# Kernel optimization log

Measured on AMD Instinct MI355X. Metric: run time of the kernel, lower is better.

Reference implementation:

```python
"""One layer of a hybrid autoregressive decoder trunk (macaron-Conformer / gMLP / memory cross-attention).

Per layer (pre-RMSNorm, plain residual adds):
  h = x + 1/2 * SwiGLU_1(RMSNorm(x))                     half-step FFN (before token mixing)
  n = RMSNorm(h);  P = n @ W_in + b_in                   single combined input projection, columns split as
      [A_glu_value | A_glu_gate | B_u | B_v | gate_A | gate_B]
      A: GLU -> causal depthwise conv (width 31) -> LayerNorm(channels) -> swish -> proj to D
      B: GELU -> split u,v -> LayerNorm(v) -> chunked (128) causal spatial gating u * (W_s v + b), 4 head groups -> proj to D
      merge: sigmoid(gate_A) * y_A + sigmoid(gate_B) * y_B  -> W_out
  h = h + merged
  h = h + CrossAttn(RMSNorm(h), RMSNorm_mem(mem))         4 heads over 256 memory tokens
  h = h + 1/2 * SwiGLU_2(RMSNorm(h))                     half-step FFN (after token mixing)
  y = RMSNorm_final(h)
Inputs: x (BATCH, SEQ, D_MODEL) f32, mem (BATCH, 256, D_MODEL) f32, per-layer params with leading DEPTH axis.
Output: (BATCH, SEQ, D_MODEL).
"""
import math
import jax, jax.numpy as jnp
from jax import lax

D_MODEL = 1024
BATCH = 2
SEQ = 16384
DEPTH = 1

N_MEM = 256
D_FF = 2816
D_CONV = D_MODEL
CONV_WIDTH = 31
D_SGU = D_MODEL
SGU_GROUPS = 4
CHUNK = 128
X_HEADS = 4
X_HEAD_DIM = D_MODEL // X_HEADS
D_IN = 2 * D_CONV + 2 * D_SGU + 2 * D_MODEL
EPS_RMS = 1e-6
EPS_LN = 1e-5


def rms_norm(x, g):
    xf = x.astype(jnp.float32)
    y = xf * lax.rsqrt(jnp.mean(xf * xf, axis=-1, keepdims=True) + EPS_RMS)
    return (y * g.astype(jnp.float32)).astype(x.dtype)


def layer_norm(x, g, b):
    xf = x.astype(jnp.float32)
    mu = jnp.mean(xf, axis=-1, keepdims=True)
    xc = xf - mu
    var = jnp.mean(xc * xc, axis=-1, keepdims=True)
    y = xc * lax.rsqrt(var + EPS_LN)
    return (y * g.astype(jnp.float32) + b.astype(jnp.float32)).astype(x.dtype)


def swiglu(x, w_gu, w_down):
    gu = x @ w_gu
    g, u = jnp.split(gu, 2, axis=-1)
    return (jax.nn.silu(g) * u) @ w_down


def causal_depthwise_conv(a, w, b):
    c = a.shape[-1]
    y = lax.conv_general_dilated(
        a, w.astype(a.dtype)[:, None, :],
        window_strides=(1,), padding=[(CONV_WIDTH - 1, 0)],
        dimension_numbers=("NWC", "WIO", "NWC"),
        feature_group_count=c)
    return y + b.astype(a.dtype)


def conformer_conv_branch(a_val, a_gate, conv_w, conv_b, ln_g, ln_b, w_a_out):
    a = a_val * jax.nn.sigmoid(a_gate)
    a = causal_depthwise_conv(a, conv_w, conv_b)
    a = jax.nn.silu(layer_norm(a, ln_g, ln_b))
    return a @ w_a_out


def spatial_gating_branch(u, v, ln_g, ln_b, sgu_w, sgu_b, w_b_out):
    bsz, s, _ = u.shape
    u = jax.nn.gelu(u)
    v = layer_norm(jax.nn.gelu(v), ln_g, ln_b)
    n_chunks = s // CHUNK
    gd = D_SGU // SGU_GROUPS
    vc = v.reshape(bsz, n_chunks, CHUNK, SGU_GROUPS, gd)
    mask = jnp.tril(jnp.ones((CHUNK, CHUNK), dtype=bool))
    w_s = jnp.where(mask[None], sgu_w, 0.0).astype(v.dtype)
    mixed = jnp.einsum("gts,bcsgd->bctgd", w_s, vc)
    mixed = mixed + jnp.transpose(sgu_b)[None, None, :, :, None].astype(v.dtype)
    out = u * mixed.reshape(bsz, s, D_SGU)
    return out @ w_b_out


def memory_cross_attention(xn, memn, w_q, w_kv, w_o):
    bsz, s, _ = xn.shape
    q = (xn @ w_q).reshape(bsz, s, X_HEADS, X_HEAD_DIM)
    kv = memn @ w_kv
    k, v = jnp.split(kv, 2, axis=-1)
    k = k.reshape(bsz, N_MEM, X_HEADS, X_HEAD_DIM)
    v = v.reshape(bsz, N_MEM, X_HEADS, X_HEAD_DIM)
    scores = jnp.einsum("bshd,bmhd->bhsm", q.astype(jnp.float32), k.astype(jnp.float32))
    p = jax.nn.softmax(scores * (1.0 / math.sqrt(X_HEAD_DIM)), axis=-1).astype(v.dtype)
    o = jnp.einsum("bhsm,bmhd->bshd", p, v).reshape(bsz, s, D_MODEL)
    return o @ w_o


def setup_inputs(seed: int = 0) -> dict:
    key = jax.random.key(seed)
    ks = jax.random.split(key, 32)

    def dense(k, shape, fan_in):
        return jax.random.normal(k, shape, jnp.float32) * (fan_in ** -0.5)

    def gain(k, shape):
        return 1.0 + 0.02 * jax.random.normal(k, shape, jnp.float32)

    def small(k, shape):
        return 0.02 * jax.random.normal(k, shape, jnp.float32)

    L = DEPTH
    return {
        "x": jax.random.normal(ks[0], (BATCH, SEQ, D_MODEL), jnp.float32),
        "mem": jax.random.normal(ks[1], (BATCH, N_MEM, D_MODEL), jnp.float32),
        "ffn1_norm": gain(ks[2], (L, D_MODEL)),
        "ffn1_w_gu": dense(ks[3], (L, D_MODEL, 2 * D_FF), D_MODEL),
        "ffn1_w_down": dense(ks[4], (L, D_FF, D_MODEL), D_FF),
        "mix_norm": gain(ks[5], (L, D_MODEL)),
        "w_in": dense(ks[6], (L, D_MODEL, D_IN), D_MODEL),
        "b_in": small(ks[7], (L, D_IN)),
        "conv_w": dense(ks[8], (L, CONV_WIDTH, D_CONV), CONV_WIDTH),
        "conv_b": small(ks[9], (L, D_CONV)),
        "conv_ln_g": gain(ks[10], (L, D_CONV)),
        "conv_ln_b": small(ks[11], (L, D_CONV)),
        "w_a_out": dense(ks[12], (L, D_CONV, D_MODEL), D_CONV),
        "sgu_ln_g": gain(ks[13], (L, D_SGU)),
        "sgu_ln_b": small(ks[14], (L, D_SGU)),
        "sgu_w": dense(ks[15], (L, SGU_GROUPS, CHUNK, CHUNK), CHUNK),
        "sgu_b": gain(ks[16], (L, SGU_GROUPS, CHUNK)),
        "w_b_out": dense(ks[17], (L, D_SGU, D_MODEL), D_SGU),
        "w_out": dense(ks[18], (L, D_MODEL, D_MODEL), D_MODEL),
        "xattn_norm": gain(ks[19], (L, D_MODEL)),
        "mem_norm": gain(ks[20], (L, D_MODEL)),
        "w_q": dense(ks[21], (L, D_MODEL, D_MODEL), D_MODEL),
        "w_kv": dense(ks[22], (L, D_MODEL, 2 * D_MODEL), D_MODEL),
        "w_o": dense(ks[23], (L, D_MODEL, D_MODEL), D_MODEL),
        "ffn2_norm": gain(ks[24], (L, D_MODEL)),
        "ffn2_w_gu": dense(ks[25], (L, D_MODEL, 2 * D_FF), D_MODEL),
        "ffn2_w_down": dense(ks[26], (L, D_FF, D_MODEL), D_FF),
        "final_norm": gain(ks[27], (D_MODEL,)),
    }


def reference(x, mem, ffn1_norm, ffn1_w_gu, ffn1_w_down, mix_norm, w_in, b_in,
              conv_w, conv_b, conv_ln_g, conv_ln_b, w_a_out,
              sgu_ln_g, sgu_ln_b, sgu_w, sgu_b, w_b_out, w_out,
              xattn_norm, mem_norm, w_q, w_kv, w_o,
              ffn2_norm, ffn2_w_gu, ffn2_w_down, final_norm):
    split_at = [D_CONV, 2 * D_CONV, 2 * D_CONV + D_SGU, 2 * D_CONV + 2 * D_SGU,
                2 * D_CONV + 2 * D_SGU + D_MODEL]
    h = x
    for l in range(DEPTH):
        h = h + 0.5 * swiglu(rms_norm(h, ffn1_norm[l]), ffn1_w_gu[l], ffn1_w_down[l])

        n = rms_norm(h, mix_norm[l])
        p = n @ w_in[l] + b_in[l]
        a_val, a_gate, b_u, b_v, g_a, g_b = jnp.split(p, split_at, axis=-1)
        y_a = conformer_conv_branch(a_val, a_gate, conv_w[l], conv_b[l],
                                    conv_ln_g[l], conv_ln_b[l], w_a_out[l])
        y_b = spatial_gating_branch(b_u, b_v, sgu_ln_g[l], sgu_ln_b[l],
                                    sgu_w[l], sgu_b[l], w_b_out[l])
        merged = jax.nn.sigmoid(g_a) * y_a + jax.nn.sigmoid(g_b) * y_b
        h = h + merged @ w_out[l]

        h = h + memory_cross_attention(rms_norm(h, xattn_norm[l]), rms_norm(mem, mem_norm[l]),
                                       w_q[l], w_kv[l], w_o[l])

        h = h + 0.5 * swiglu(rms_norm(h, ffn2_norm[l]), ffn2_w_gu[l], ffn2_w_down[l])
    return rms_norm(h, final_norm)
```

## Files before the change

### kernel.hip

```cpp
#include <hip/hip_runtime.h>
#include <hip/hip_cooperative_groups.h>
#include <cstdio>
namespace cg = cooperative_groups;

#include <cstring>
#include <utility>
namespace pg8 {
#define PG8_LAS __attribute__((address_space(3)))
typedef unsigned short bf16_t;
typedef short bf16x8 __attribute__((ext_vector_type(8)));
typedef float f32x4 __attribute__((ext_vector_type(4)));
typedef unsigned u32x4 __attribute__((ext_vector_type(4)));
constexpr int BM = 256, BK = 64, HALF = 128, HTB = HALF * BK * 2  , STAGE_BYTES = 8 * HTB, NXCD = 8, WGM = 8;

__host__ __device__ __forceinline__ int lds_byte(int r, int c) { const int st = (r >> 4) * 2 + (c >> 5), rr = r & 15, cc = c & 31, ob = rr * 64 + cc * 2; return st * 1024 + (ob ^ (((ob >> 9) & 1) << 5)); }
__host__ __device__ __forceinline__ void stage_rc(int b, int& R, int& C) { const int st = b / 1024, sb = b % 1024, swz = sb ^ (((sb >> 9) & 1) << 5); R = (st >> 1) * 16 + swz / 64; C = (st & 1) * 32 + (swz % 64) / 2; }
__host__ __device__ __forceinline__ int perm32(int rho) { const int n = rho >> 4, i = rho & 15; return 8 * (i >> 2) + 4 * n + (i & 3); }

struct Unit { int pm, pn; };
struct Gemm { const bf16_t* A; const bf16_t* Bt; int M, N, K; };

struct StaticOrder {
    int nM, nN, nwg, G, c;
    __host__ __device__ void init(int M, int N, int G_, int c_) { nM = M / BM; nN = N / BM; nwg = nM * nN; G = G_; c = c_; }
    __host__ __device__ bool next(int i, Unit& u) const {
        const long L = (long)i * G + c; if (L >= nwg) return false;
        int wgid = (int)L; { const int q = nwg / NXCD, r = nwg % NXCD, xcd = wgid % NXCD, off = wgid / NXCD; wgid = (xcd < r ? xcd * (q + 1) : r * (q + 1) + (xcd - r) * q) + off; }
        const int nig = WGM * nN, gid = wgid / nig, fm = gid * WGM, gsz = (nM - fm) < WGM ? (nM - fm) : WGM;
        u.pm = fm + ((wgid % nig) % gsz); u.pn = (wgid % nig) / gsz; return true;
    }
    __device__ __forceinline__ void a_ready(const Unit&) const {}
    __device__ __forceinline__ void done(const Unit&) const {}
};

template <class Epi, class Sched, bool ALIGN_EPI = false, bool SP2 = false>
__device__ __forceinline__ void gemm_phase(PG8_LAS unsigned char* lds, const Gemm g, const Sched& S, const Epi& E) {
    const int tid = threadIdx.x, wid = __builtin_amdgcn_readfirstlane(tid >> 6), lane = tid & 63, wr = wid >> 2, wc = wid & 3, fr = lane & 15, fq = lane >> 4;
    const int K = g.K, nt = K / BK;
    unsigned voffA[2], voffB[2];
#pragma unroll
    for (int i = 0; i < 2; ++i) { int R, C; stage_rc(tid * 16 + i * 8192, R, C); const int Rb = Epi::PERM ? ((R & ~31) + perm32(R & 31)) : R;
        voffA[i] = (unsigned)(R * K + C) * 2u; voffB[i] = (unsigned)(Rb * K + C) * 2u; }
    const size_t kstep = (size_t)(BK * 2);
    const size_t hstep = (size_t)HALF * K * 2;
    const size_t tstep = 2 * hstep;
    const unsigned ldsw = (unsigned)wid * 1024u;
    const int aoff = lds_byte(wr * 64 + fr, fq * 8), boff = lds_byte(wc * 32 + fr, fq * 8);
#define PG8_SA(b, h) (((b) * 2 + (h)) * HTB)
#define PG8_SB(b, h) ((4 + (b) * 2 + (h)) * HTB)
#define PG8_STAGE(bufoff, gbase, voff) do { _Pragma("unroll") for (int _i = 0; _i < 2; ++_i) \
        __builtin_amdgcn_global_load_lds((const unsigned*)((const char*)(gbase) + (voff)[_i]), (PG8_LAS unsigned*)(lds + (bufoff) + ldsw + _i * 8192), 16, 0, 0); } while (0)
#define PG8_LDA(dst, b, h) do { _Pragma("unroll") for (int m = 0; m < 4; ++m) _Pragma("unroll") for (int k = 0; k < 2; ++k) dst[m][k] = *(const PG8_LAS bf16x8*)(lds + PG8_SA(b, h) + aoff + m * 2048 + k * 1024); } while (0)
#define PG8_LDB(dst, b, h) do { _Pragma("unroll") for (int n = 0; n < 2; ++n) _Pragma("unroll") for (int k = 0; k < 2; ++k) dst[n][k] = *(const PG8_LAS bf16x8*)(lds + PG8_SB(b, h) + boff + n * 2048 + k * 1024); } while (0)
#define PG8_MMA(ai, bj, At, Bt) do { __builtin_amdgcn_s_setprio(1); _Pragma("unroll") for (int m = 0; m < 4; ++m) _Pragma("unroll") for (int n = 0; n < 2; ++n) _Pragma("unroll") for (int k = 0; k < 2; ++k) \
        acc[ai][bj][m][n] = __builtin_amdgcn_mfma_f32_16x16x32_bf16(Bt[n][k], At[m][k], acc[ai][bj][m][n], 0, 0, 0); __builtin_amdgcn_s_setprio(0); } while (0)
#define PG8_WAIT_V(n) asm volatile("s_waitcnt vmcnt(" #n ")" ::: "memory")
#define PG8_WAIT_L(n) asm volatile("s_waitcnt lgkmcnt(" #n ")" ::: "memory")
#define PG8_BAR __builtin_amdgcn_s_barrier()
#define PG8_SCHED __builtin_amdgcn_sched_barrier(0)
    Unit cur, nxt; int ui = 0;
    if (!S.next(0, cur)) return;
    f32x4 acc[2][2][4][2];
#pragma unroll
    for (int a = 0; a < 2; ++a)
#pragma unroll
        for (int b = 0; b < 2; ++b)
#pragma unroll
            for (int m = 0; m < 4; ++m)
#pragma unroll
                for (int n = 0; n < 2; ++n) acc[a][b][m][n] = (f32x4){0.f, 0.f, 0.f, 0.f};
    bf16x8 At[4][2], B0[2][2], B1[2][2];
    const char* cA = (const char*)g.A + (size_t)cur.pm * tstep; const char* cB = (const char*)g.Bt + (size_t)cur.pn * tstep;
    S.a_ready(cur);
    if constexpr (SP2) {
        PG8_STAGE(PG8_SB(0, 0), cB, voffB); PG8_STAGE(PG8_SB(0, 1), cB + hstep, voffB); PG8_STAGE(PG8_SA(0, 0), cA, voffA); PG8_STAGE(PG8_SA(0, 1), cA + hstep, voffA);
        if (wr == 1) PG8_BAR;
        PG8_WAIT_V(2); PG8_BAR;
        PG8_STAGE(PG8_SB(1, 0), cB + kstep, voffB); PG8_STAGE(PG8_SA(1, 0), cA + kstep, voffA); PG8_STAGE(PG8_SB(1, 1), cB + hstep + kstep, voffB);
        PG8_WAIT_V(6); PG8_BAR;
    } else {
        PG8_STAGE(PG8_SB(0, 0), cB, voffB); PG8_STAGE(PG8_SA(0, 0), cA, voffA); PG8_STAGE(PG8_SB(0, 1), cB + hstep, voffB); PG8_STAGE(PG8_SA(0, 1), cA + hstep, voffA);
        if (wr == 1) PG8_BAR;
        PG8_WAIT_V(4); PG8_BAR;
        PG8_STAGE(PG8_SB(1, 0), cB + kstep, voffB); PG8_STAGE(PG8_SA(1, 0), cA + kstep, voffA); PG8_STAGE(PG8_SB(1, 1), cB + hstep + kstep, voffB);
        PG8_WAIT_V(6); PG8_BAR;
    }
    for (;;) {
        const bool has_next = S.next(ui + 1, nxt);
        const char* nA = has_next ? (const char*)g.A + (size_t)nxt.pm * tstep : cA; const char* nB = has_next ? (const char*)g.Bt + (size_t)nxt.pn * tstep : cB;
        for (int t = 0; t < nt; t += 2) {
            const bool last = (t == nt - 2);
            const char* a1 = cA + (size_t)(t + 1) * kstep;
            const char* a2 = last ? nA : cA + (size_t)(t + 2) * kstep; const char* b2 = last ? nB : cB + (size_t)(t + 2) * kstep;
            const char* a3 = a2 + kstep; const char* b3 = b2 + kstep;
            if (last && has_next) S.a_ready(nxt);
            if constexpr (Epi::MIDK) { if (t == (nt >> 1)) E.mid(acc, cur, wr, wc, fr, fq); }
            if constexpr (SP2) {
            PG8_LDB(B0, 0, 0); PG8_LDB(B1, 0, 1); PG8_SCHED; PG8_LDA(At, 0, 0); PG8_STAGE(PG8_SA(1, 1), a1 + hstep, voffA);
            PG8_WAIT_V(8); PG8_WAIT_L(0); PG8_BAR; PG8_MMA(0, 0, At, B0); PG8_MMA(0, 1, At, B1); PG8_BAR; PG8_SCHED;
            PG8_LDA(At, 0, 1); PG8_STAGE(PG8_SB(0, 0), b2, voffB); PG8_STAGE(PG8_SB(0, 1), b2 + hstep, voffB); PG8_STAGE(PG8_SA(0, 0), a2, voffA);
            PG8_WAIT_V(8); PG8_WAIT_L(0); PG8_BAR; PG8_MMA(1, 0, At, B0); PG8_MMA(1, 1, At, B1); PG8_BAR; PG8_SCHED;
            PG8_LDB(B0, 1, 0); PG8_LDB(B1, 1, 1); PG8_SCHED; PG8_LDA(At, 1, 0); PG8_STAGE(PG8_SA(0, 1), a2 + hstep, voffA);
            PG8_WAIT_V(8); PG8_WAIT_L(0); PG8_BAR; PG8_MMA(0, 0, At, B0); PG8_MMA(0, 1, At, B1); PG8_BAR; PG8_SCHED;
            PG8_LDA(At, 1, 1); PG8_STAGE(PG8_SB(1, 0), b3, voffB); PG8_STAGE(PG8_SB(1, 1), b3 + hstep, voffB); PG8_STAGE(PG8_SA(1, 0), a3, voffA);
            PG8_WAIT_V(8); PG8_WAIT_L(0); PG8_BAR; PG8_MMA(1, 0, At, B0); PG8_MMA(1, 1, At, B1); PG8_BAR; PG8_SCHED;
            } else {
            PG8_LDB(B0, 0, 0); PG8_SCHED; PG8_LDA(At, 0, 0); PG8_STAGE(PG8_SA(1, 1), a1 + hstep, voffA);
            PG8_WAIT_L(8); PG8_BAR; PG8_WAIT_L(0); PG8_MMA(0, 0, At, B0); PG8_BAR; PG8_SCHED;
            PG8_LDB(B1, 0, 1); PG8_STAGE(PG8_SB(0, 0), b2, voffB);
            PG8_BAR; PG8_WAIT_L(0); PG8_MMA(0, 1, At, B1); PG8_BAR;
            PG8_LDA(At, 0, 1); PG8_STAGE(PG8_SA(0, 0), a2, voffA);
            PG8_BAR; PG8_WAIT_L(0); PG8_MMA(1, 0, At, B0); PG8_BAR; PG8_SCHED;
            PG8_STAGE(PG8_SB(0, 1), b2 + hstep, voffB);
            PG8_WAIT_V(6); PG8_BAR; PG8_MMA(1, 1, At, B1); PG8_BAR;
            PG8_LDB(B0, 1, 0); PG8_SCHED; PG8_LDA(At, 1, 0); PG8_STAGE(PG8_SA(0, 1), a2 + hstep, voffA);
            PG8_WAIT_L(8); PG8_BAR; PG8_WAIT_L(0); PG8_MMA(0, 0, At, B0); PG8_BAR; PG8_SCHED;
            PG8_LDB(B1, 1, 1); PG8_STAGE(PG8_SB(1, 0), b3, voffB);
            PG8_BAR; PG8_WAIT_L(0); PG8_MMA(0, 1, At, B1); PG8_BAR;
            PG8_LDA(At, 1, 1); PG8_STAGE(PG8_SA(1, 0), a3, voffA);
            PG8_BAR; PG8_WAIT_L(0); PG8_MMA(1, 0, At, B0); PG8_BAR; PG8_SCHED;
            PG8_STAGE(PG8_SB(1, 1), b3 + hstep, voffB);
            PG8_WAIT_V(6); PG8_BAR; PG8_MMA(1, 1, At, B1); PG8_BAR;
            }
        }
        if constexpr (ALIGN_EPI) { if (wr == 0) PG8_BAR; }
        if constexpr (!Epi::AFTER_DRAIN) { E(acc, cur, wr, wc, fr, fq); S.done(cur); }
        if (!has_next) break;
#pragma unroll
        for (int a = 0; a < 2; ++a)
#pragma unroll
            for (int b = 0; b < 2; ++b)
#pragma unroll
                for (int m = 0; m < 4; ++m)
#pragma unroll
                    for (int n = 0; n < 2; ++n) acc[a][b][m][n] = (f32x4){0.f, 0.f, 0.f, 0.f};
        cur = nxt; cA = nA; cB = nB; ++ui;
        if constexpr (ALIGN_EPI) { if (wr == 1) PG8_BAR; }
    }
    PG8_WAIT_V(0);
    if constexpr (!ALIGN_EPI) { if (wr == 0) PG8_BAR; }
    PG8_BAR;
    if constexpr (Epi::AFTER_DRAIN) { E.fused(acc, cur, wr, wc, fr, fq, lds, wid, lane); S.done(cur); }
#undef PG8_SA
#undef PG8_SB
#undef PG8_STAGE
#undef PG8_LDA
#undef PG8_LDB
#undef PG8_MMA
#undef PG8_WAIT_V
#undef PG8_WAIT_L
#undef PG8_BAR
#undef PG8_SCHED
}
}

using pg8::bf16_t; using pg8::bf16x8; using pg8::f32x4; using pg8::u32x4; using pg8::Unit;
#define LAS __attribute__((address_space(3)))
typedef unsigned u32x2 __attribute__((ext_vector_type(2)));
typedef float f32x2 __attribute__((ext_vector_type(2)));

constexpr int MTOK = 32768, DM = 1024, DFF = 2816, SEQ = 16384, NMEM = 256, DIN = 6144;
constexpr int NTHR = 512;
constexpr size_t MiB = 1024 * 1024;
constexpr size_t WS_W = 0;
constexpr size_t OW_GU1 = 0, OW_DN1 = OW_GU1 + (size_t)5632 * 1024 * 2, OW_IN = OW_DN1 + (size_t)1024 * 2816 * 2, OW_A = OW_IN + (size_t)6144 * 1024 * 2,
                 OW_B = OW_A + 2 * MiB, OW_OUT = OW_B + 2 * MiB, OW_Q = OW_OUT + 2 * MiB, OW_O = OW_Q + 2 * MiB, OW_KV = OW_O + 2 * MiB,
                 OW_GU2 = OW_KV + 4 * MiB, OW_DN2 = OW_GU2 + (size_t)5632 * 1024 * 2, OW_END = OW_DN2 + (size_t)1024 * 2816 * 2;
static_assert(OW_END <= 64 * MiB, "weights region");
constexpr size_t WS_HB = 64 * MiB;
constexpr size_t WS_R1 = 128 * MiB;
constexpr size_t SLOT = 64 * MiB;
constexpr size_t WS_SS = 448 * MiB;
constexpr size_t WS_VST = 450 * MiB;
constexpr size_t WS_KB = 454 * MiB;
constexpr size_t WS_VT = 455 * MiB;
constexpr size_t WS_MEMN = 456 * MiB;
constexpr size_t WS_END = 457 * MiB;
constexpr int LDS_BYTES = 256 * 528;

struct WDesc { const float* src; bf16_t* dst; const float* ksc; int K, Nsrc, Nout, mode; float csc; int ldd; };
struct Params {
    const float* in[28]; float* out; unsigned char* ws;
    WDesc wd[11];
    int ph_lo, ph_hi;
};

__device__ __forceinline__ unsigned pk2(float lo, float hi) { unsigned r; asm volatile("v_cvt_pk_bf16_f32 %0, %1, %2" : "=v"(r) : "v"(lo), "v"(hi)); return r; }
__device__ __forceinline__ float bflo(unsigned w) { return __uint_as_float(w << 16); }
__device__ __forceinline__ float bfhi(unsigned w) { return __uint_as_float(w & 0xffff0000u); }
__device__ __forceinline__ float fsigmoid(float x) { return __builtin_amdgcn_rcpf(1.0f + __expf(-x)); }
__device__ __forceinline__ float fsilu(float x) { return x * fsigmoid(x); }
__device__ __forceinline__ float fgelu(float x) { return x * fsigmoid(1.5957691216057308f * (x + 0.044715f * x * x * x)); }
__device__ __forceinline__ float row_rs(const float* ss, int row) {
    const f32x4* p = (const f32x4*)(ss + (size_t)row * 16);
    const f32x4 a = p[0], b = p[1], c = p[2], d = p[3];
    const float s = ((a[0] + a[1]) + (a[2] + a[3])) + ((b[0] + b[1]) + (b[2] + b[3])) + ((c[0] + c[1]) + (c[2] + c[3])) + ((d[0] + d[1]) + (d[2] + d[3]));
    return rsqrtf(s * (1.0f / 1024.0f) + 1e-6f);
}
__device__ __forceinline__ float xor16_32_sum(float v) { v += __shfl_xor(v, 16); v += __shfl_xor(v, 32); return v; }

struct EpiSwiglu {
    static constexpr bool PERM = true, AFTER_DRAIN = false, MIDK = false;
    bf16_t* out; const float* ss;
    __device__ __forceinline__ void operator()(const f32x4 (&acc)[2][2][4][2], const Unit& u, int wr, int wc, int fr, int fq) const {
        const int row0 = u.pm * 256 + wr * 64 + fr, col0 = u.pn * 128 + wc * 32 + 8 * fq;
#pragma unroll
        for (int ai = 0; ai < 2; ++ai)
#pragma unroll
            for (int m = 0; m < 4; ++m) {
                const int row = row0 + ai * 128 + m * 16; const float r = row_rs(ss, row);
                u32x4 w;
#pragma unroll
                for (int n = 0; n < 2; ++n)
#pragma unroll
                    for (int jj = 0; jj < 2; ++jj) {
                        const float g0 = r * acc[ai][0][m][n][2 * jj], g1 = r * acc[ai][0][m][n][2 * jj + 1];
                        const float u0 = r * acc[ai][1][m][n][2 * jj], u1 = r * acc[ai][1][m][n][2 * jj + 1];
                        w[n * 2 + jj] = pk2(fsilu(g0) * u0, fsilu(g1) * u1);
                    }
                *(u32x4*)(out + (size_t)row * DFF + col0) = w;
            }
    }
};
struct EpiRes {
    static constexpr bool PERM = true, AFTER_DRAIN = false, MIDK = false;
    bf16_t* h; float* ss; float scale;
    __device__ __forceinline__ void operator()(const f32x4 (&acc)[2][2][4][2], const Unit& u, int wr, int wc, int fr, int fq) const {
        const int row0 = u.pm * 256 + wr * 64 + fr, col0 = u.pn * 256 + wc * 32 + 8 * fq;
#pragma unroll
        for (int ai = 0; ai < 2; ++ai)
#pragma unroll
            for (int m = 0; m < 4; ++m) {
                const int row = row0 + ai * 128 + m * 16; float sq = 0.f;
#pragma unroll
                for (int bj = 0; bj < 2; ++bj) {
                    const size_t o = (size_t)row * DM + col0 + bj * 128;
                    const u32x4 x = *(const u32x4*)(h + o);
                    f32x4 x0, x1; x0[0] = bflo(x[0]); x0[1] = bfhi(x[0]); x0[2] = bflo(x[1]); x0[3] = bfhi(x[1]); x1[0] = bflo(x[2]); x1[1] = bfhi(x[2]); x1[2] = bflo(x[3]); x1[3] = bfhi(x[3]);
                    const f32x4 v0 = x0 + scale * acc[ai][bj][m][0], v1 = x1 + scale * acc[ai][bj][m][1];
                    sq += (v0[0] * v0[0] + v0[1] * v0[1]) + (v0[2] * v0[2] + v0[3] * v0[3]) + (v1[0] * v1[0] + v1[1] * v1[1]) + (v1[2] * v1[2] + v1[3] * v1[3]);
                    u32x4 w; w[0] = pk2(v0[0], v0[1]); w[1] = pk2(v0[2], v0[3]); w[2] = pk2(v1[0], v1[1]); w[3] = pk2(v1[2], v1[3]); *(u32x4*)(h + o) = w;
                }
                sq = xor16_32_sum(sq);
                if (fq == 0) ss[(size_t)row * 16 + u.pn * 4 + wc] = sq;
            }
    }
};
struct EpiWin {
    static constexpr bool PERM = true, AFTER_DRAIN = false, MIDK = false;
    const float* ss; const float* bias; bf16_t* a_out; bf16_t* g_out; float* vst; bf16_t* xr;
    __device__ __forceinline__ void operator()(const f32x4 (&acc)[2][2][4][2], const Unit& u, int wr, int wc, int fr, int fq) const {
        const int row0 = u.pm * 256 + wr * 64 + fr; const int pn = u.pn;
        if (pn < 8) {
            const int col0 = pn * 128 + wc * 32 + 8 * fq;
            const f32x4 bv0 = *(const f32x4*)(bias + col0), bv1 = *(const f32x4*)(bias + col0 + 4), bg0 = *(const f32x4*)(bias + 1024 + col0), bg1 = *(const f32x4*)(bias + 1024 + col0 + 4);
#pragma unroll
            for (int ai = 0; ai < 2; ++ai)
#pragma unroll
                for (int m = 0; m < 4; ++m) {
                    const int row = row0 + ai * 128 + m * 16; const float r = row_rs(ss, row);
                    const f32x4 v0 = r * acc[ai][0][m][0] + bv0, v1 = r * acc[ai][0][m][1] + bv1, g0 = r * acc[ai][1][m][0] + bg0, g1 = r * acc[ai][1][m][1] + bg1;
                    u32x4 w;
                    w[0] = pk2(v0[0] * fsigmoid(g0[0]), v0[1] * fsigmoid(g0[1])); w[1] = pk2(v0[2] * fsigmoid(g0[2]), v0[3] * fsigmoid(g0[3]));
                    w[2] = pk2(v1[0] * fsigmoid(g1[0]), v1[1] * fsigmoid(g1[1])); w[3] = pk2(v1[2] * fsigmoid(g1[2]), v1[3] * fsigmoid(g1[3]));
                    *(u32x4*)(a_out + (size_t)row * DM + col0) = w;
                }
        } else {
            const int idx = (pn - 8) >> 2; const int cb = ((pn - 8) & 3) * 256 + wc * 32 + 8 * fq;
            bf16_t* ob = idx == 0 ? xr : g_out + (size_t)idx * MTOK * DM; const int ldo = idx == 0 ? 2 * DM : DM;
            f32x4 b[2][2];
#pragma unroll
            for (int bj = 0; bj < 2; ++bj) { b[bj][0] = *(const f32x4*)(bias + 2048 + idx * 1024 + cb + bj * 128); b[bj][1] = *(const f32x4*)(bias + 2048 + idx * 1024 + cb + bj * 128 + 4); }
#pragma unroll
            for (int ai = 0; ai < 2; ++ai)
#pragma unroll
                for (int m = 0; m < 4; ++m) {
                    const int row = row0 + ai * 128 + m * 16; const float r = row_rs(ss, row);
                    float s1 = 0.f, s2 = 0.f;
#pragma unroll
                    for (int bj = 0; bj < 2; ++bj) {
                        f32x4 v0 = r * acc[ai][bj][m][0] + b[bj][0], v1 = r * acc[ai][bj][m][1] + b[bj][1];
                        if (idx < 2) {
#pragma unroll
                            for (int j = 0; j < 4; ++j) { v0[j] = fgelu(v0[j]); v1[j] = fgelu(v1[j]); }
                        } else {
#pragma unroll
                            for (int j = 0; j < 4; ++j) { v0[j] = fsigmoid(v0[j]); v1[j] = fsigmoid(v1[j]); }
                        }
                        s1 += (v0[0] + v0[1]) + (v0[2] + v0[3]) + (v1[0] + v1[1]) + (v1[2] + v1[3]);
                        s2 += (v0[0] * v0[0] + v0[1] * v0[1]) + (v0[2] * v0[2] + v0[3] * v0[3]) + (v1[0] * v1[0] + v1[1] * v1[1]) + (v1[2] * v1[2] + v1[3] * v1[3]);
                        u32x4 w; w[0] = pk2(v0[0], v0[1]); w[1] = pk2(v0[2], v0[3]); w[2] = pk2(v1[0], v1[1]); w[3] = pk2(v1[2], v1[3]);
                        *(u32x4*)(ob + (size_t)row * ldo + cb + bj * 128) = w;
                    }
                    if (idx == 1) {
                        s1 = xor16_32_sum(s1); s2 = xor16_32_sum(s2);
                        if (fq == 0) { f32x2 st; st[0] = s1; st[1] = s2; *(f32x2*)(vst + ((size_t)row * 16 + (pn - 12) * 4 + wc) * 2) = st; }
                    }
                }
        }
    }
};
struct EpiDual {
    static constexpr bool PERM = true, AFTER_DRAIN = false, MIDK = true;
    const bf16_t* sga; const bf16_t* sgb; bf16_t* ob;
    __device__ __forceinline__ void mid(f32x4 (&acc)[2][2][4][2], const Unit& u, int wr, int wc, int fr, int fq) const {
        int row0 = u.pm * 256 + wr * 64 + fr; const int col0 = u.pn * 256 + wc * 32 + 8 * fq;
        asm volatile("" : "+v"(row0));
#pragma unroll
        for (int ai = 0; ai < 2; ++ai)
#pragma unroll
            for (int m = 0; m < 4; ++m)
#pragma unroll
                for (int bj = 0; bj < 2; ++bj) {
                    const size_t o = (size_t)(row0 + ai * 128 + m * 16) * DM + col0 + bj * 128;
                    const u32x4 ga = *(const u32x4*)(sga + o), gb = *(const u32x4*)(sgb + o);
#pragma unroll
                    for (int e = 0; e < 4; ++e) {
                        const float r0 = bflo(ga[e]) * __builtin_amdgcn_rcpf(bflo(gb[e])), r1 = bfhi(ga[e]) * __builtin_amdgcn_rcpf(bfhi(gb[e]));
                        acc[ai][bj][m][e >> 1][(e & 1) * 2] *= r0; acc[ai][bj][m][e >> 1][(e & 1) * 2 + 1] *= r1;
                    }
                    if (bj == 1 && (m & 1)) __builtin_amdgcn_sched_barrier(0);
                }
    }
    __device__ __forceinline__ void operator()(const f32x4 (&acc)[2][2][4][2], const Unit& u, int wr, int wc, int fr, int fq) const {
        const int row0 = u.pm * 256 + wr * 64 + fr, col0 = u.pn * 256 + wc * 32 + 8 * fq;
#pragma unroll
        for (int ai = 0; ai < 2; ++ai)
#pragma unroll
            for (int m = 0; m < 4; ++m)
#pragma unroll
                for (int bj = 0; bj < 2; ++bj) {
// ... 253 lines not shown
                const float* sp = sw + ((size_t)g * 128 + t) * 128 + s8;
                const f32x4 x0 = *(const f32x4*)sp, x1 = *(const f32x4*)(sp + 4);
                float f[8] = {x0[0], x0[1], x0[2], x0[3], x1[0], x1[1], x1[2], x1[3]};
#pragma unroll
                for (int j = 0; j < 8; ++j) if (s8 + j > t) f[j] = 0.f;
                u32x4 o; o[0] = pk2(f[0], f[1]); o[1] = pk2(f[2], f[3]); o[2] = pk2(f[4], f[5]); o[3] = pk2(f[6], f[7]);
                *(LAS u32x4*)(Wl + t * 272 + s8 * 2) = o;
            }
        }
        if (tid < 128) {
            const f32x4* p = (const f32x4*)(vst + (size_t)(c * 128 + tid) * 32);
            float s1 = 0.f, s2 = 0.f;
#pragma unroll
            for (int q = 0; q < 8; ++q) { const f32x4 x = p[q]; s1 += x[0] + x[2]; s2 += x[1] + x[3]; }
            const float mean = s1 * (1.0f / 1024.0f), var = s2 * (1.0f / 1024.0f) - mean * mean;
            stat[tid * 2] = mean; stat[tid * 2 + 1] = rsqrtf(var + 1e-5f);
        }
        __syncthreads();
#pragma unroll
        for (int i = 0; i < 8; ++i) {
            const int e = tid + NTHR * i, s = e >> 5, c8 = (e & 31) * 8;
            const u32x4 raw = *(const u32x4*)(gv + (size_t)(c * 128 + s) * DM + g * 256 + c8);
            const float mean = stat[s * 2], rstd = stat[s * 2 + 1];
            const f32x4 g0 = *(const f32x4*)(lng + g * 256 + c8), g1 = *(const f32x4*)(lng + g * 256 + c8 + 4), b0 = *(const f32x4*)(lnb + g * 256 + c8), b1 = *(const f32x4*)(lnb + g * 256 + c8 + 4);
            float f[8] = {bflo(raw[0]), bfhi(raw[0]), bflo(raw[1]), bfhi(raw[1]), bflo(raw[2]), bfhi(raw[2]), bflo(raw[3]), bfhi(raw[3])};
#pragma unroll
            for (int j = 0; j < 4; ++j) { f[j] = (f[j] - mean) * rstd * g0[j] + b0[j]; f[4 + j] = (f[4 + j] - mean) * rstd * g1[j] + b1[j]; }
            u32x2 o0, o1; o0[0] = pk2(f[0], f[1]); o0[1] = pk2(f[2], f[3]); o1[0] = pk2(f[4], f[5]); o1[1] = pk2(f[6], f[7]);
            *(LAS u32x2*)(Vl + s * 520 + c8 * 2) = o0; *(LAS u32x2*)(Vl + s * 520 + c8 * 2 + 8) = o1;
        }
        __syncthreads();
        f32x4 acc[2][8];
#pragma unroll
        for (int db = 0; db < 2; ++db)
#pragma unroll
            for (int tb = 0; tb < 8; ++tb) acc[db][tb] = (f32x4){0.f, 0.f, 0.f, 0.f};
#pragma unroll
        for (int ks = 0; ks < 4; ++ks) {
            bf16x8 vf[2];
#pragma unroll
            for (int db = 0; db < 2; ++db)
#pragma unroll
                for (int e = 0; e < 8; ++e) vf[db][e] = *(const LAS short*)(Vl + (32 * ks + 8 * fq + e) * 520 + (32 * wave + 16 * db + fr) * 2);
#pragma unroll
            for (int tb = 0; tb < 8; ++tb) {
                if (16 * tb + 15 >= 32 * ks) {
                    const bf16x8 wf = *(const LAS bf16x8*)(Wl + (16 * tb + fr) * 272 + (32 * ks + 8 * fq) * 2);
#pragma unroll
                    for (int db = 0; db < 2; ++db) acc[db][tb] = __builtin_amdgcn_mfma_f32_16x16x32_bf16(vf[db], wf, acc[db][tb], 0, 0, 0);
                }
            }
        }
#pragma unroll
        for (int tb = 0; tb < 8; ++tb) {
            const int t = 16 * tb + fr; const size_t row = (size_t)c * 128 + t; const float bias = sbias[g * 128 + t];
#pragma unroll
            for (int db = 0; db < 2; ++db) {
                const size_t o = row * (2 * DM) + g * 256 + 32 * wave + 16 * db + 4 * fq;
                const u32x2 uu = *(const u32x2*)(xr + o);
                u32x2 w; w[0] = pk2(bflo(uu[0]) * (acc[db][tb][0] + bias), bfhi(uu[0]) * (acc[db][tb][1] + bias)); w[1] = pk2(bflo(uu[1]) * (acc[db][tb][2] + bias), bfhi(uu[1]) * (acc[db][tb][3] + bias));
                *(u32x2*)(xr + o) = w;
            }
        }
    }
    __syncthreads();
}

__device__ void attn_phase(unsigned char* lds_g, const Params& P) {
    LAS unsigned char* lds = (LAS unsigned char*)lds_g;
    const int tid = threadIdx.x, lane = tid & 63, wave = tid >> 6, fr = lane & 15, fq = lane >> 4, G = gridDim.x;
    const bf16_t* q = (const bf16_t*)(P.ws + WS_R1 + 3 * SLOT); bf16_t* o = (bf16_t*)(P.ws + WS_R1 + 4 * SLOT);
    const bf16_t* Kb = (const bf16_t*)(P.ws + WS_KB); const bf16_t* Vt = (const bf16_t*)(P.ws + WS_VT);
    for (int u = blockIdx.x; u < 512; u += G) {
        const int bh = u >> 6, qb = u & 63, b = bh >> 2, h = bh & 3;
        const size_t rowq = (size_t)b * SEQ + qb * 256 + wave * 32 + fr;
        __syncthreads();
#pragma unroll
        for (int i = 0; i < 16; ++i) {
            const int e = tid + NTHR * i, r = e >> 5, cc = e & 31;
            *(LAS u32x4*)(lds + r * 528 + cc * 16) = *(const u32x4*)(Kb + ((size_t)bh * 256 + r) * 256 + cc * 8);
        }
        const bf16_t* qp = q + rowq * DM + h * 256 + fq * 8;
        bf16x8 qn0 = *(const bf16x8*)qp, qn1 = *(const bf16x8*)(qp + 16 * DM);
        __syncthreads();
        f32x4 S[16][2];
#pragma unroll
        for (int kb = 0; kb < 16; ++kb) { S[kb][0] = (f32x4){0.f, 0.f, 0.f, 0.f}; S[kb][1] = (f32x4){0.f, 0.f, 0.f, 0.f}; }
#pragma unroll 1
        for (int ks = 0; ks < 8; ++ks) {
            const bf16x8 q0 = qn0, q1 = qn1;
            const int kn = ks < 7 ? ks + 1 : 7;
            qn0 = *(const bf16x8*)(qp + kn * 32); qn1 = *(const bf16x8*)(qp + 16 * DM + kn * 32);
            const LAS unsigned char* kp = lds + fr * 528 + (32 * ks + 8 * fq) * 2;
#pragma unroll
            for (int kb = 0; kb < 16; ++kb) {
                const bf16x8 kf = *(const LAS bf16x8*)(kp + kb * 16 * 528);
                S[kb][0] = __builtin_amdgcn_mfma_f32_16x16x32_bf16(kf, q0, S[kb][0], 0, 0, 0);
                S[kb][1] = __builtin_amdgcn_mfma_f32_16x16x32_bf16(kf, q1, S[kb][1], 0, 0, 0);
                if ((kb & 3) == 3) __builtin_amdgcn_sched_barrier(0);
            }
        }
        float inv[2];
#pragma unroll
        for (int nb = 0; nb < 2; ++nb) {
            float mx = -3.0e38f;
#pragma unroll
            for (int kb = 0; kb < 16; ++kb) mx = fmaxf(fmaxf(fmaxf(S[kb][nb][0], S[kb][nb][1]), fmaxf(S[kb][nb][2], S[kb][nb][3])), mx);
            mx = fmaxf(mx, __shfl_xor(mx, 16)); mx = fmaxf(mx, __shfl_xor(mx, 32));
            float sum = 0.f;
#pragma unroll
            for (int kb = 0; kb < 16; ++kb)
#pragma unroll
                for (int j = 0; j < 4; ++j) { const float p = __expf(S[kb][nb][j] - mx); S[kb][nb][j] = p; sum += p; }
            sum = xor16_32_sum(sum);
            inv[nb] = 1.0f / sum;
        }
        bf16x8 pf[8][2];
#pragma unroll
        for (int c = 0; c < 8; ++c)
#pragma unroll
            for (int nb = 0; nb < 2; ++nb) {
                u32x4 w; w[0] = pk2(S[2 * c][nb][0], S[2 * c][nb][1]); w[1] = pk2(S[2 * c][nb][2], S[2 * c][nb][3]); w[2] = pk2(S[2 * c + 1][nb][0], S[2 * c + 1][nb][1]); w[3] = pk2(S[2 * c + 1][nb][2], S[2 * c + 1][nb][3]);
                pf[c][nb] = __builtin_bit_cast(bf16x8, w);
            }
        __syncthreads();
        __builtin_amdgcn_sched_barrier(0);
#pragma unroll
        for (int i = 0; i < 16; ++i) {
            const int e = tid + NTHR * i, r = e >> 5, cc = e & 31;
            *(LAS u32x4*)(lds + r * 528 + cc * 16) = *(const u32x4*)(Vt + ((size_t)bh * 256 + r) * 256 + cc * 8);
        }
        __syncthreads();
#pragma unroll 1
        for (int dq = 0; dq < 4; ++dq) {
            const LAS unsigned char* vp = lds + (64 * dq + fr) * 528 + 16 * fq;
            f32x4 O[4][2];
#pragma unroll
            for (int db = 0; db < 4; ++db) { O[db][0] = (f32x4){0.f, 0.f, 0.f, 0.f}; O[db][1] = (f32x4){0.f, 0.f, 0.f, 0.f}; }
#pragma unroll
            for (int db = 0; db < 4; ++db)
#pragma unroll
                for (int c = 0; c < 8; ++c) {
                    const bf16x8 vf = *(const LAS bf16x8*)(vp + db * 16 * 528 + c * 64);
                    O[db][0] = __builtin_amdgcn_mfma_f32_16x16x32_bf16(vf, pf[c][0], O[db][0], 0, 0, 0);
                    O[db][1] = __builtin_amdgcn_mfma_f32_16x16x32_bf16(vf, pf[c][1], O[db][1], 0, 0, 0);
                }
#pragma unroll
            for (int nb = 0; nb < 2; ++nb)
#pragma unroll
                for (int db = 0; db < 4; ++db) {
                    u32x2 w; w[0] = pk2(O[db][nb][0] * inv[nb], O[db][nb][1] * inv[nb]); w[1] = pk2(O[db][nb][2] * inv[nb], O[db][nb][3] * inv[nb]);
                    *(u32x2*)(o + (rowq + nb * 16) * DM + h * 256 + 64 * dq + 16 * db + 4 * fq) = w;
                }
        }
    }
    __syncthreads();
}

template <class Epi> __device__ __forceinline__ void run_gemm(unsigned char* lds, const bf16_t* A, const bf16_t* Bt, int M, int N, int K, const Epi& E) {
    pg8::Gemm g{A, Bt, M, N, K}; pg8::StaticOrder S; S.init(M, N, (int)gridDim.x, (int)blockIdx.x);
    pg8::gemm_phase<Epi, pg8::StaticOrder, true, true>((PG8_LAS unsigned char*)lds, g, S, E);
}

__global__ void __launch_bounds__(NTHR, 2) mega_fwd(Params P) {
    extern __shared__ __attribute__((aligned(16))) unsigned char lds[];
    cg::grid_group grid = cg::this_grid();
    const int lo = P.ph_lo, hi = P.ph_hi;
    unsigned char* ws = P.ws;
    bf16_t* W = (bf16_t*)(ws + WS_W);
    bf16_t* HB = (bf16_t*)(ws + WS_HB);
    bf16_t* S0 = (bf16_t*)(ws + WS_R1), *S1 = (bf16_t*)(ws + WS_R1 + SLOT), *S3 = (bf16_t*)(ws + WS_R1 + 3 * SLOT), *S4 = (bf16_t*)(ws + WS_R1 + 4 * SLOT);
    bf16_t* X = (bf16_t*)P.out;
    float* SS = (float*)(ws + WS_SS); float* VST = (float*)(ws + WS_VST);
#ifndef PHMASK
#define PHMASK 0x1fff
#endif
#define IN(k) (((PHMASK >> (k)) & 1) && lo <= (k) && (k) < hi)
#define SEAM(k) do { if (IN(k) && IN((k) + 1)) grid.sync(); } while (0)
    if (IN(0)) prep_phase(lds, P);
    SEAM(0);
    if (IN(1)) {
        kv_phase(lds, P);
        run_gemm(lds, HB, (const bf16_t*)((unsigned char*)W + OW_GU1), MTOK, 2 * DFF, DM, EpiSwiglu{S0, SS});
    }
    SEAM(1);
    if (IN(2)) run_gemm(lds, S0, (const bf16_t*)((unsigned char*)W + OW_DN1), MTOK, DM, DFF, EpiRes{HB, SS, 0.5f});
    SEAM(2);
    if (IN(3)) run_gemm(lds, HB, (const bf16_t*)((unsigned char*)W + OW_IN), MTOK, DIN, DM, EpiWin{SS, P.in[7], S0, S1, VST, X + DM});
    SEAM(3);
    if (IN(4)) { conv_phase(lds, P); sgu_phase(lds, P); }
    SEAM(4);
    if (IN(5)) run_gemm(lds, X, (const bf16_t*)((unsigned char*)W + OW_A), MTOK, DM, 2 * DM, EpiDual{S3, S4, S1});
    SEAM(5);
    if (IN(6)) run_gemm(lds, S1, (const bf16_t*)((unsigned char*)W + OW_OUT), MTOK, DM, DM, EpiRes{HB, SS, 1.0f});
    SEAM(6);
    if (IN(7)) run_gemm(lds, HB, (const bf16_t*)((unsigned char*)W + OW_Q), MTOK, DM, DM, EpiGate<2>{nullptr, nullptr, S3, SS});
    SEAM(7);
    if (IN(8)) attn_phase(lds, P);
    SEAM(8);
    if (IN(9)) run_gemm(lds, S4, (const bf16_t*)((unsigned char*)W + OW_O), MTOK, DM, DM, EpiRes{HB, SS, 1.0f});
    SEAM(9);
    if (IN(10)) run_gemm(lds, HB, (const bf16_t*)((unsigned char*)W + OW_GU2), MTOK, 2 * DFF, DM, EpiSwiglu{S0, SS});
    SEAM(10);
    if (IN(11)) run_gemm(lds, S0, (const bf16_t*)((unsigned char*)W + OW_DN2), MTOK, DM, DFF, EpiRes{HB, SS, 0.5f});
    SEAM(11);
    if (IN(12)) final_phase(P);
#undef IN
#undef SEAM
}
constexpr int NPHASE = 13;

#ifndef DBL
#define DBL 0
#endif
#ifndef N_LAUNCH_PER_PHASE
#define N_LAUNCH_PER_PHASE 0
#endif

extern "C" void kernel_launch(void* const* d_in, const int* in_sizes, int n_in, void* d_out, int out_size, void* d_ws, size_t ws_size, hipStream_t stream) {
    static int grid_blocks = 0;
    if (!grid_blocks) {
        int dev = 0, cus = 0, per_cu = 0;
        hipGetDevice(&dev);
        hipDeviceGetAttribute(&cus, hipDeviceAttributeMultiprocessorCount, dev);
        hipFuncSetAttribute((const void*)mega_fwd, hipFuncAttributeMaxDynamicSharedMemorySize, LDS_BYTES);
        hipOccupancyMaxActiveBlocksPerMultiprocessor(&per_cu, (const void*)mega_fwd, NTHR, LDS_BYTES);
        if (per_cu < 1) { fprintf(stderr, "occupancy query says %d blocks/CU\n", per_cu); per_cu = 1; }
        grid_blocks = cus * per_cu;
        if (ws_size < WS_END || n_in != 28) fprintf(stderr, "unexpected ws_size %zu / n_in %d\n", ws_size, n_in);
    }
    Params p;
    memset(&p, 0, sizeof(p));
    for (int i = 0; i < 28; ++i) p.in[i] = (const float*)d_in[i];
    p.out = (float*)d_out; p.ws = (unsigned char*)d_ws;
    unsigned char* W = (unsigned char*)d_ws + WS_W;
    auto setw = [&](int i, int src, size_t off, int K, int Nsrc, int Nout, int mode, int ksc, float csc) {
        p.wd[i].src = (const float*)d_in[src]; p.wd[i].dst = (bf16_t*)(W + off); p.wd[i].ksc = ksc >= 0 ? (const float*)d_in[ksc] : nullptr;
        p.wd[i].K = K; p.wd[i].Nsrc = Nsrc; p.wd[i].Nout = Nout; p.wd[i].mode = mode; p.wd[i].csc = csc; p.wd[i].ldd = K; };
    setw(0, 3, OW_GU1, 1024, 5632, 5632, 1, 2, 1.0f);
    setw(1, 4, OW_DN1, 2816, 1024, 1024, 0, -1, 1.0f);
    setw(2, 6, OW_IN, 1024, 6144, 6144, 2, 5, 1.0f);
    setw(3, 12, OW_A, 1024, 1024, 1024, 0, -1, 1.0f);
    setw(4, 17, OW_A + 2048, 1024, 1024, 1024, 0, -1, 1.0f);
    p.wd[3].ldd = 2048; p.wd[4].ldd = 2048;
    setw(5, 18, OW_OUT, 1024, 1024, 1024, 0, -1, 1.0f);
    setw(6, 21, OW_Q, 1024, 1024, 1024, 0, 19, 0.0625f);
    setw(7, 23, OW_O, 1024, 1024, 1024, 0, -1, 1.0f);
    setw(8, 22, OW_KV, 1024, 2048, 2048, 0, -1, 1.0f);
    setw(9, 25, OW_GU2, 1024, 5632, 5632, 1, 24, 1.0f);
    setw(10, 26, OW_DN2, 2816, 1024, 1024, 0, -1, 1.0f);
#if N_LAUNCH_PER_PHASE
    for (int ph = 0; ph < NPHASE; ++ph) {
        p.ph_lo = ph; p.ph_hi = ph + 1;
        for (int r = 0; r <= ((DBL >> ph) & 1); ++r) hipLaunchKernelGGL(mega_fwd, dim3(grid_blocks), dim3(NTHR), LDS_BYTES, stream, p);
    }
#else
    p.ph_lo = 0; p.ph_hi = NPHASE;
    void* args[] = {&p};
    hipError_t e = hipLaunchCooperativeKernel((const void*)mega_fwd, dim3(grid_blocks), dim3(NTHR), args, LDS_BYTES, stream);
    if (e != hipSuccess) fprintf(stderr, "cooperative launch failed: %s (grid %d)\n", hipGetErrorString(e), grid_blocks);
#endif
}
```

Measured before the change: 2.409 ms.

## Replace cooperative grid.sync with hierarchical per-XCD atomic barrier

Swaps cg grid.sync at every phase seam except the first for a custom two-level barrier. Blocks first count arrivals per XCD, then one leader per XCD arrives at a top-level counter, and a per-XCD generation word releases local waiters. The aim is to cut cross-die atomic contention and grid-sync latency across the roughly dozen seams of the persistent megakernel. It adds a memset of the barrier region before each launch, 64 bytes of LDS, timeout/spin-cap fallbacks, and a risk of subtle memory-ordering bugs.

```diff
diff --git a/kernel.hip b/kernel.hip
--- a/kernel.hip
+++ b/kernel.hip
@@ -175,8 +175,10 @@
 constexpr size_t WS_KB = 454 * MiB;
 constexpr size_t WS_VT = 455 * MiB;
 constexpr size_t WS_MEMN = 456 * MiB;
-constexpr size_t WS_END = 457 * MiB;
-constexpr int LDS_BYTES = 256 * 528;
+constexpr size_t WS_BAR = 457 * MiB;
+constexpr size_t WS_END = 458 * MiB;
+constexpr int LDS_IMG = 256 * 528;
+constexpr int LDS_BYTES = LDS_IMG + 64;
 
 struct WDesc { const float* src; bf16_t* dst; const float* ksc; int K, Nsrc, Nout, mode; float csc; int ldd; };
 struct Params {
@@ -736,6 +738,74 @@
                     u32x2 w; w[0] = pk2(O[db][nb][0] * inv[nb], O[db][nb][1] * inv[nb]); w[1] = pk2(O[db][nb][2] * inv[nb], O[db][nb][3] * inv[nb]);
                     *(u32x2*)(o + (rowq + nb * 16) * DM + h * 256 + 64 * dq + 16 * db + 4 * fq) = w;
                 }
+        }
+    }
+    __syncthreads();
+}
+
+#define XB_TMO      128
+#define XB_XCNT(j)  (256  + 64 * (j))
+#define XB_XSUB(j)  (1280 + 64 * (j))
+#define XB_XGEN(j)  (2304 + 64 * (j))
+#define XB_TOP      3328
+#define XB_TOPGEN   3392
+#define XCD_BAR_WORDS 3456
+#define XB_SPIN_CAP (1u << 18)
+
+__device__ __forceinline__ unsigned xb_ld(unsigned* p)              { return __hip_atomic_load(p, __ATOMIC_RELAXED, __HIP_MEMORY_SCOPE_AGENT); }
+__device__ __forceinline__ unsigned xb_add(unsigned* p, unsigned v) { return __hip_atomic_fetch_add(p, v, __ATOMIC_RELAXED, __HIP_MEMORY_SCOPE_AGENT); }
+__device__ __forceinline__ unsigned xb_xcc_id() { return (unsigned)__builtin_amdgcn_s_getreg((3 << 11) | 20) & 0xFu; }
+#define XB_SPIN(cond, bar) do { unsigned _sp = 0; while (cond) { __builtin_amdgcn_s_sleep(1); \
+    if ((++_sp & 255u) == 0u) { if (xb_ld(&(bar)[XB_TMO])) break; if (_sp > XB_SPIN_CAP) { atomicAdd(&(bar)[XB_TMO], 1u); break; } } } } while (0)
+
+struct XcdBarrier {
+    unsigned* bar; unsigned x;
+    volatile LAS unsigned* st;
+};
+
+__device__ __forceinline__ XcdBarrier xcd_barrier_post(unsigned* bar, volatile LAS unsigned* st) {
+    XcdBarrier b; b.bar = bar; b.x = xb_xcc_id(); b.st = st;
+    if (threadIdx.x == 0) (void)xb_add(&bar[XB_XCNT(b.x)], 1u);
+    return b;
+}
+__device__ __forceinline__ void xcd_barrier_complete(unsigned* bar, unsigned x, unsigned& nloc, unsigned& nx) {
+    const unsigned G = gridDim.x * gridDim.y * gridDim.z;
+    unsigned sum, cnt, mine, sp = 0u;
+    for (;;) {
+        sum = 0u; cnt = 0u; mine = 0u;
+#pragma unroll
+        for (unsigned j = 0; j < 16; ++j) { const unsigned c = xb_ld(&bar[XB_XCNT(j)]); sum += c; cnt += (c > 0u) ? 1u : 0u; mine = (j == x) ? c : mine; }
+        if (sum == G) break;
+        __builtin_amdgcn_s_sleep(1);
+        if ((++sp & 255u) == 0u) { if (xb_ld(&bar[XB_TMO])) break; if (sp > XB_SPIN_CAP) { atomicAdd(&bar[XB_TMO], 1u); break; } }
+    }
+    nloc = mine > 0u ? mine : 1u; nx = cnt > 0u ? cnt : 1u;
+}
+
+__device__ __forceinline__ void xcd_barrier(const XcdBarrier& b) {
+    asm volatile("s_waitcnt vmcnt(0)" ::: "memory");
+    __syncthreads();
+    if (threadIdx.x == 0) {
+        unsigned* bar = b.bar;
+        __builtin_amdgcn_s_waitcnt(0);
+        unsigned nloc = b.st[0], nx = b.st[1];
+        if (nloc == 0u) { xcd_barrier_complete(bar, b.x, nloc, nx); b.st[0] = nloc; b.st[1] = nx; }
+        const unsigned old = xb_add(&bar[XB_XSUB(b.x)], 1u);
+        const unsigned gen = old / nloc;
+        if (old + 1u == (gen + 1u) * nloc) {
+            __builtin_amdgcn_fence(__ATOMIC_RELEASE, "agent");
+            asm volatile("s_waitcnt vmcnt(0)" ::: "memory");
+            const unsigned og = xb_add(&bar[XB_TOP], 1u);
+            const unsigned tg = og / nx;
+            if (og + 1u == (tg + 1u) * nx) xb_add(&bar[XB_TOPGEN], 1u);
+            else XB_SPIN(xb_ld(&bar[XB_TOPGEN]) == tg, bar);
+            __builtin_amdgcn_fence(__ATOMIC_ACQUIRE, "agent");
+            xb_add(&bar[XB_XGEN(b.x)], 1u);
+            asm volatile("s_waitcnt vmcnt(0)" ::: "memory");
+        } else {
+            XB_SPIN(xb_ld(&bar[XB_XGEN(b.x)]) == gen, bar);
+            __builtin_amdgcn_fence(__ATOMIC_ACQUIRE, "agent");
+            asm volatile("s_waitcnt vmcnt(0)" ::: "memory");
         }
     }
     __syncthreads();
@@ -760,7 +830,12 @@
 #define PHMASK 0x1fff
 #endif
 #define IN(k) (((PHMASK >> (k)) & 1) && lo <= (k) && (k) < hi)
-#define SEAM(k) do { if (IN(k) && IN((k) + 1)) grid.sync(); } while (0)
+#define SEAM(k) do { if (IN(k) && IN((k) + 1)) { if ((k) == 0) grid.sync(); else xcd_barrier(xb); } } while (0)
+    volatile LAS unsigned* xst = (volatile LAS unsigned*)((LAS unsigned char*)lds + LDS_IMG);
+    if (threadIdx.x == 0) { xst[0] = 0u; xst[1] = 0u; }
+    __syncthreads();
+    XcdBarrier xb; xb.bar = (unsigned*)(ws + WS_BAR); xb.x = 0; xb.st = xst;
+    if (hi - lo > 1) xb = xcd_barrier_post((unsigned*)(ws + WS_BAR), xst);
     if (IN(0)) prep_phase(lds, P);
     SEAM(0);
     if (IN(1)) {
@@ -840,6 +915,7 @@
     }
 #else
     p.ph_lo = 0; p.ph_hi = NPHASE;
+    (void)hipMemsetAsync((unsigned char*)d_ws + WS_BAR, 0, XCD_BAR_WORDS * 4, stream);
     void* args[] = {&p};
     hipError_t e = hipLaunchCooperativeKernel((const void*)mega_fwd, dim3(grid_blocks), dim3(NTHR), args, LDS_BYTES, stream);
     if (e != hipSuccess) fprintf(stderr, "cooperative launch failed: %s (grid %d)\n", hipGetErrorString(e), grid_blocks);
```

Result: faster. 2.137 ms (-11.3%).
